# Kernel optimization log

Hardware: AMD Instinct MI355X
Metric: run time of the kernel (lower is better)

The kernel has to match this reference:

```python
"""Hybrid post-norm (DeepNorm) decoder trunk, DEPTH layers, causal.

Each layer (Conformer-style macaron with DeepNorm post-LayerNorm):
  x <- LN(alpha*x + 0.5*SwiGLU_1(x))
  x <- LN(alpha*x + HybridMixer(x))
  x <- LN(alpha*x + 0.5*SwiGLU_2(x))
HybridMixer: one combined input projection whose columns are partitioned among
three parallel head groups reading the same (already normalised) stream:
  A  Conformer conv module   (256 channels: GLU -> causal depthwise conv k=31 -> LN -> swish)
  B  forgetting attention    (4 heads x 64, cumulative log-forget-gate logit bias, no rotary)
  C  dilated sliding-window  (8 heads x 64, rotary, (window,dilation) in (128,1),(512,4),(2048,16),
                              branches merged by their softmax denominators)
Group outputs are concatenated (256+256+512 = D_MODEL) into one output projection.
Input x: (BATCH, SEQ, D_MODEL) float32. Output: (BATCH, SEQ, D_MODEL).
"""
import jax, jax.numpy as jnp
from jax import lax
import numpy as np

D_MODEL = 1024
BATCH = 4
SEQ = 4096
DEPTH = 2

HEAD_DIM = 64
CONV_CH = D_MODEL // 4
FOX_HEADS = (D_MODEL // 4) // HEAD_DIM
DIL_HEADS = (D_MODEL // 2) // HEAD_DIM
FOX_W = FOX_HEADS * HEAD_DIM
DIL_W = DIL_HEADS * HEAD_DIM
CONV_K = 31
DIL_CONFIGS = ((128, 1), (512, 4), (2048, 16))
BLK = 128
ROPE_THETA = 10000.0
D_FF = 2816
ALPHA = (2 * DEPTH) ** 0.25
BETA = (8 * DEPTH) ** -0.25
LN_EPS = 1e-5
FORGET_BIAS_CENTER = 3.0
IN_WIDTHS = (CONV_CH, CONV_CH, FOX_W, FOX_W, FOX_W, FOX_HEADS, DIL_W, DIL_W, DIL_W)
IN_COLS = sum(IN_WIDTHS)
SPLIT_POINTS = tuple(int(v) for v in np.cumsum(IN_WIDTHS)[:-1])


def layer_norm(x, g, b):
    xf = x.astype(jnp.float32)
    mu = jnp.mean(xf, axis=-1, keepdims=True)
    var = jnp.mean(jnp.square(xf - mu), axis=-1, keepdims=True)
    return ((xf - mu) * lax.rsqrt(var + LN_EPS)).astype(x.dtype) * g + b


def swiglu_ffn(x, w_in, w_out):
    gate, up = jnp.split(x @ w_in, 2, axis=-1)
    return (jax.nn.silu(gate) * up) @ w_out


def rope(t, positions):
    inv = 1.0 / (ROPE_THETA ** (jnp.arange(0, HEAD_DIM, 2, dtype=jnp.float32) / HEAD_DIM))
    ang = positions.astype(jnp.float32)[:, None] * inv[None, :]
    ang = jnp.concatenate([ang, ang], axis=-1)
    cos = jnp.cos(ang).astype(t.dtype)
    sin = jnp.sin(ang).astype(t.dtype)
    t1, t2 = jnp.split(t, 2, axis=-1)
    return t * cos + jnp.concatenate([-t2, t1], axis=-1) * sin


def conv_module(val, gate, conv_w, conv_b, g, b):
    u = val * jax.nn.sigmoid(gate)
    u = lax.conv_general_dilated(
        u, conv_w[:, None, :].astype(u.dtype), window_strides=(1,),
        padding=[(CONV_K - 1, 0)], dimension_numbers=('NWC', 'WIO', 'NWC'),
        feature_group_count=CONV_CH) + conv_b
    return jax.nn.silu(layer_norm(u, g, b))


def forgetting_attention(q, k, v, f_logit, f_bias):
    bsz, nh, s_len, dh = q.shape
    log_f = jax.nn.log_sigmoid((f_logit + f_bias).astype(jnp.float32))
    cum = jnp.cumsum(log_f, axis=1).transpose(0, 2, 1)
    nq = s_len // BLK
    qb = q.reshape(bsz, nh, nq, BLK, dh).transpose(2, 0, 1, 3, 4)
    cb = cum.reshape(bsz, nh, nq, BLK).transpose(2, 0, 1, 3)
    kpos = jnp.arange(s_len)
    scale = HEAD_DIM ** -0.5

    def block(args):
        qi, ci, start = args
        s = jnp.einsum('bhqe,bhke->bhqk', qi, k).astype(jnp.float32) * scale
        s = s + (ci[..., :, None] - cum[..., None, :])
        qpos = start + jnp.arange(BLK)
        s = jnp.where(kpos[None, :] <= qpos[:, None], s, -jnp.inf)
        p = jax.nn.softmax(s, axis=-1)
        return jnp.einsum('bhqk,bhke->bhqe', p.astype(v.dtype), v)

    out = lax.map(block, (qb, cb, jnp.arange(nq) * BLK))
    return out.transpose(1, 2, 0, 3, 4).reshape(bsz, nh, s_len, dh)


def dilated_branch(q, k, v, window, dilation):
    bsz, nh, s_len, dh = q.shape
    span = window // dilation
    seg = dilation * BLK
    s_pad = -(-s_len // seg) * seg
    m_len = s_pad // dilation
    nb = m_len // BLK

    def to_sub(t):
        t = jnp.pad(t, ((0, 0), (0, 0), (0, s_pad - s_len), (0, 0)))
        t = t.reshape(bsz, nh, m_len, dilation, dh).transpose(0, 1, 3, 2, 4)
        return t.reshape(bsz, nh, dilation, nb, BLK, dh)

    def with_prev(t):
        prev = jnp.pad(t, ((0, 0), (0, 0), (0, 0), (1, 0), (0, 0), (0, 0)))[:, :, :, :-1]
        return jnp.concatenate([prev, t], axis=4)

    qs = to_sub(q)
    kw = with_prev(to_sub(k))
    vw = with_prev(to_sub(v))
    s = jnp.einsum('bhrnqe,bhrnke->bhrnqk', qs, kw).astype(jnp.float32)
    qm = jnp.arange(nb)[:, None, None] * BLK + jnp.arange(BLK)[None, :, None]
    km = jnp.arange(nb)[:, None, None] * BLK + jnp.arange(2 * BLK)[None, None, :] - BLK
    dist = qm - km
    valid = (km >= 0) & (dist >= 0) & (dist <= span)
    s = jnp.where(valid, s, -jnp.inf)
    mx = jnp.max(s, axis=-1, keepdims=True)
    p = jnp.exp(s - mx)
    den = jnp.sum(p, axis=-1, keepdims=True)
    o = jnp.einsum('bhrnqk,bhrnke->bhrnqe', (p / den).astype(v.dtype), vw)
    lse = (mx + jnp.log(den))[..., 0]
    o = o.reshape(bsz, nh, dilation, m_len, dh).transpose(0, 1, 3, 2, 4)
    o = o.reshape(bsz, nh, s_pad, dh)[:, :, :s_len]
    lse = lse.reshape(bsz, nh, dilation, m_len).transpose(0, 1, 3, 2)
    lse = lse.reshape(bsz, nh, s_pad)[:, :, :s_len]
    return o, lse


def dilated_attention(q, k, v):
    branches = [dilated_branch(q, k, v, w, d) for w, d in DIL_CONFIGS]
    outs = jnp.stack([o for o, _ in branches], axis=0)
    lses = jnp.stack([l for _, l in branches], axis=0)
    wts = jax.nn.softmax(lses, axis=0)
    return jnp.einsum('nbhs,nbhse->bhse', wts.astype(outs.dtype), outs)


def hybrid_mixer(x, w_in, w_o, f_bias, conv_w, conv_b, conv_g, conv_beta, positions):
    bsz, s_len, _ = x.shape
    proj = x @ w_in
    a_val, a_gate, bq, bk, bv, bf, cq, ck, cv = jnp.split(proj, SPLIT_POINTS, axis=-1)

    def heads(t, nh):
        return t.reshape(bsz, s_len, nh, HEAD_DIM).transpose(0, 2, 1, 3)

    def merge(t):
        return t.transpose(0, 2, 1, 3).reshape(bsz, s_len, -1)

    y_a = conv_module(a_val, a_gate, conv_w, conv_b, conv_g, conv_beta)
    y_b = forgetting_attention(heads(bq, FOX_HEADS), heads(bk, FOX_HEADS),
                               heads(bv, FOX_HEADS), bf, f_bias)
    qc = rope(heads(cq, DIL_HEADS), positions) * (HEAD_DIM ** -0.5)
    kc = rope(heads(ck, DIL_HEADS), positions)
    y_c = dilated_attention(qc, kc, heads(cv, DIL_HEADS))
    y = jnp.concatenate([y_a, merge(y_b), merge(y_c)], axis=-1)
    return y @ w_o


def setup_inputs(seed: int = 0) -> dict:
    key = jax.random.key(seed)
    ks = jax.random.split(key, 12)
    f32 = jnp.float32
    x = jax.random.normal(ks[0], (BATCH, SEQ, D_MODEL), f32)
    w_in = jax.random.normal(ks[1], (DEPTH, D_MODEL, IN_COLS), f32) * D_MODEL ** -0.5
    w_o = jax.random.normal(ks[2], (DEPTH, D_MODEL, D_MODEL), f32) * (D_MODEL ** -0.5) * BETA
    forget_bias = FORGET_BIAS_CENTER + 0.5 * jax.random.normal(ks[3], (DEPTH, FOX_HEADS), f32)
    conv_w = jax.random.normal(ks[4], (DEPTH, CONV_K, CONV_CH), f32) * CONV_K ** -0.5
    conv_b = 0.02 * jax.random.normal(ks[5], (DEPTH, CONV_CH), f32)
    conv_ln_g = 1.0 + 0.02 * jax.random.normal(ks[6], (DEPTH, CONV_CH), f32)
    conv_ln_b = 0.02 * jax.random.normal(ks[7], (DEPTH, CONV_CH), f32)
    ffn_w_in = jax.random.normal(ks[8], (DEPTH, 2, D_MODEL, 2 * D_FF), f32) * D_MODEL ** -0.5
    ffn_w_out = jax.random.normal(ks[9], (DEPTH, 2, D_FF, D_MODEL), f32) * (D_FF ** -0.5) * BETA
    ln_g = 1.0 + 0.02 * jax.random.normal(ks[10], (DEPTH, 3, D_MODEL), f32)
    ln_b = 0.02 * jax.random.normal(ks[11], (DEPTH, 3, D_MODEL), f32)
    return {"x": x, "w_in": w_in, "w_o": w_o, "forget_bias": forget_bias,
            "conv_w": conv_w, "conv_b": conv_b, "conv_ln_g": conv_ln_g,
            "conv_ln_b": conv_ln_b, "ffn_w_in": ffn_w_in, "ffn_w_out": ffn_w_out,
            "ln_g": ln_g, "ln_b": ln_b}


def reference(x, w_in, w_o, forget_bias, conv_w, conv_b, conv_ln_g, conv_ln_b,
              ffn_w_in, ffn_w_out, ln_g, ln_b):
    positions = jnp.arange(x.shape[1])
    h = x
    for l in range(DEPTH):
        h = layer_norm(ALPHA * h + 0.5 * swiglu_ffn(h, ffn_w_in[l, 0], ffn_w_out[l, 0]),
                       ln_g[l, 0], ln_b[l, 0])
        h = layer_norm(ALPHA * h + hybrid_mixer(h, w_in[l], w_o[l], forget_bias[l], conv_w[l],
                                                conv_b[l], conv_ln_g[l], conv_ln_b[l], positions),
                       ln_g[l, 1], ln_b[l, 1])
        h = layer_norm(ALPHA * h + 0.5 * swiglu_ffn(h, ffn_w_in[l, 1], ffn_w_out[l, 1]),
                       ln_g[l, 2], ln_b[l, 2])
    return h
```

## Files before the change

### kernel.hip

```cpp
#include <hip/hip_runtime.h>
#include <hip/hip_cooperative_groups.h>
#include <cstdio>
#include <cstdint>
#include <cmath>
namespace cg = cooperative_groups;
namespace pg8 {
#define PG8_LAS __attribute__((address_space(3)))
typedef unsigned short bf16_t;
typedef short bf16x8 __attribute__((ext_vector_type(8)));
typedef float f32x4 __attribute__((ext_vector_type(4)));
typedef unsigned u32x4 __attribute__((ext_vector_type(4)));
constexpr int BM = 256, BK = 64, HALF = 128, HTB = HALF * BK * 2  , STAGE_BYTES = 8 * HTB, NXCD = 8, WGM = 8;

__host__ __device__ __forceinline__ int lds_byte(int r, int c) { const int st = (r >> 4) * 2 + (c >> 5), rr = r & 15, cc = c & 31, ob = rr * 64 + cc * 2; return st * 1024 + (ob ^ (((ob >> 9) & 1) << 5)); }
__host__ __device__ __forceinline__ void stage_rc(int b, int& R, int& C) { const int st = b / 1024, sb = b % 1024, swz = sb ^ (((sb >> 9) & 1) << 5); R = (st >> 1) * 16 + swz / 64; C = (st & 1) * 32 + (swz % 64) / 2; }
__host__ __device__ __forceinline__ int perm32(int rho) { const int n = rho >> 4, i = rho & 15; return 8 * (i >> 2) + 4 * n + (i & 3); }

struct Unit { int pm, pn; };
struct Gemm { const bf16_t* A; const bf16_t* Bt; int M, N, K; };

struct StaticOrder {
    int nM, nN, nwg, G, c;
    __host__ __device__ void init(int M, int N, int G_, int c_) { nM = M / BM; nN = N / BM; nwg = nM * nN; G = G_; c = c_; }
    __host__ __device__ bool next(int i, Unit& u) const {
// ... 116 lines not shown
    if constexpr (!ALIGN_EPI) { if (wr == 0) PG8_BAR; }
    PG8_BAR;
    if constexpr (Epi::AFTER_DRAIN) { E.fused(acc, cur, wr, wc, fr, fq, lds, wid, lane); S.done(cur); }
#undef PG8_SA
#undef PG8_SB
#undef PG8_STAGE
#undef PG8_LDA
#undef PG8_LDB
#undef PG8_MMA
#undef PG8_WAIT_V
#undef PG8_WAIT_L
#undef PG8_BAR
#undef PG8_SCHED
}
}

#define LAS __attribute__((address_space(3)))
typedef unsigned short bf16;
typedef short bf16x8 __attribute__((ext_vector_type(8)));
typedef short s16x4 __attribute__((ext_vector_type(4)));
typedef float f32x4 __attribute__((ext_vector_type(4)));
typedef float f32x16 __attribute__((ext_vector_type(16)));
typedef unsigned u32x4 __attribute__((ext_vector_type(4)));
typedef unsigned u32x2 __attribute__((ext_vector_type(2)));
typedef float f32x2_t __attribute__((ext_vector_type(2)));
typedef __bf16 bf16x2_t __attribute__((ext_vector_type(2)));

constexpr int NB = 4, SEQ = 4096, DM = 1024, MTOK = NB * SEQ, DFF = 2816, NPROJ = 2816, INCOLS = 2820;
constexpr float ALPHA = 1.41421356237309515f, LN_EPS = 1e-5f, LOG2E = 1.4426950408889634f;
constexpr size_t MiB = 1u << 20;
constexpr size_t WS_CTL = 0, WS_ROPE = 1 * MiB, WS_W1T = 2 * MiB, WS_W2T = 46 * MiB, WS_WINT = 68 * MiB, WS_WOT = 79 * MiB, WS_HB = 83 * MiB, WS_LGF = 115 * MiB,
                 WS_ACT = 116 * MiB, WS_AV = 116 * MiB, WS_AG = 124 * MiB, WS_BQ = 132 * MiB, WS_BK = 140 * MiB, WS_BVT = 148 * MiB, WS_CQ = 156 * MiB, WS_CK = 172 * MiB,
                 WS_CVT1 = 188 * MiB, WS_CVT4 = 204 * MiB, WS_CVT16 = 220 * MiB, WS_YCAT = 236 * MiB, WS_END = 268 * MiB;
constexpr int LDS_BYTES = 147456, LDS_MISC = 131072;
constexpr int NTHR = 512;
constexpr int CW_BAR = 4096;
#define XCD_BAR_WORDS 3456

__device__ __forceinline__ unsigned cvtpk(float lo, float hi) { f32x2_t v = {lo, hi}; bf16x2_t b = __builtin_convertvector(v, bf16x2_t); return __builtin_bit_cast(unsigned, b); }
__device__ __forceinline__ unsigned short f2bf(float f) { return (unsigned short)(cvtpk(f, 0.f) & 0xffffu); }
__device__ __forceinline__ float bf2f(unsigned short b) { return __builtin_bit_cast(float, (unsigned)b << 16); }
__device__ __forceinline__ float wave_sum(float v) {
#pragma unroll
    for (int o = 1; o < 64; o <<= 1) v += __shfl_xor(v, o);
    return v;
}
__device__ __forceinline__ float silu_f(float g) { return g * __builtin_amdgcn_rcpf(1.f + __expf(-g)); }
__device__ __forceinline__ float sigmoid_f(float g) { return __builtin_amdgcn_rcpf(1.f + __expf(-g)); }

struct EpiSwiGLU {
    static constexpr bool PERM = true, AFTER_DRAIN = false;
    bf16* O;
    __device__ __forceinline__ void operator()(const pg8::f32x4 (&acc)[2][2][4][2], const pg8::Unit& u, int wr, int wc, int fr, int fq) const {
        const int row0 = u.pm * 256 + wr * 64 + fr, col0 = u.pn * 128 + wc * 32 + 8 * fq;
#pragma unroll
        for (int ai = 0; ai < 2; ++ai)
#pragma unroll
            for (int m = 0; m < 4; ++m) {
                const pg8::f32x4 g0 = acc[ai][0][m][0], g1 = acc[ai][0][m][1], u0 = acc[ai][1][m][0], u1 = acc[ai][1][m][1];
                u32x4 w;
                w.x = pg8::cvt_pk_bf16(silu_f(g0[0]) * u0[0], silu_f(g0[1]) * u0[1]); w.y = pg8::cvt_pk_bf16(silu_f(g0[2]) * u0[2], silu_f(g0[3]) * u0[3]);
                w.z = pg8::cvt_pk_bf16(silu_f(g1[0]) * u1[0], silu_f(g1[1]) * u1[1]); w.w = pg8::cvt_pk_bf16(silu_f(g1[2]) * u1[2], silu_f(g1[3]) * u1[3]);
                *(u32x4*)(O + (size_t)(row0 + ai * 128 + m * 16) * DFF + col0) = w;
            }
    }
};
struct EpiResid {
// ... 22 lines not shown
    __device__ __forceinline__ void operator()(const pg8::f32x4 (&acc)[2][2][4][2], const pg8::Unit& u, int wr, int wc, int fr, int fq) const {
        const int pn = u.pn;
        const int rbase = u.pm * 256 + wr * 64;
        if (pn <= 3) {
#pragma unroll
            for (int ai = 0; ai < 2; ++ai)
#pragma unroll
                for (int m = 0; m < 4; ++m)
#pragma unroll
                    for (int bj = 0; bj < 2; ++bj) {
                        const int row = rbase + ai * 128 + m * 16 + fr, cl = bj * 128 + wc * 32 + 8 * fq;
                        const pg8::f32x4 v0 = acc[ai][bj][m][0], v1 = acc[ai][bj][m][1];
                        u32x4 w; w.x = pg8::cvt_pk_bf16(v0[0], v0[1]); w.y = pg8::cvt_pk_bf16(v0[2], v0[3]); w.z = pg8::cvt_pk_bf16(v1[0], v1[1]); w.w = pg8::cvt_pk_bf16(v1[2], v1[3]);
                        if (pn <= 1) { bf16* dst = (pn == 0 ? AV : AG) + (size_t)row * 256 + cl; *(u32x4*)dst = w; }
                        else { const int b = row >> 12, s = row & 4095, head = cl >> 6, dd = cl & 63;
                               bf16* dst = (pn == 2 ? BQ : BK) + ((size_t)((b * 4 + head) * 4096 + s)) * 64 + dd; *(u32x4*)dst = w; }
                    }
        } else if (pn == 4) {
#pragma unroll
            for (int ai = 0; ai < 2; ++ai)
#pragma unroll
                for (int m = 0; m < 4; ++m)
#pragma unroll
                    for (int bj = 0; bj < 2; ++bj) {
                        const int row = rbase + ai * 128 + m * 16 + fr, cl = bj * 128 + wc * 32 + 8 * fq;
                        const int b = row >> 12, s = row & 4095, head = cl >> 6, dd = cl & 63;
                        bf16* dst = BVT + ((size_t)((b * 4 + head) * 64 + dd)) * 4096 + s;
#pragma unroll
                        for (int n = 0; n < 2; ++n)
#pragma unroll
                            for (int e = 0; e < 4; ++e) dst[(size_t)(4 * n + e) * 4096] = f2bf(acc[ai][bj][m][n][e]);
                    }
        } else if (pn <= 8) {
            const bool isq = pn <= 6; const float sc = isq ? 0.125f : 1.0f; const int hb = ((pn - 5) & 1) * 4;
            bf16* base = isq ? CQ : CK;
#pragma unroll
            for (int ai = 0; ai < 2; ++ai)
#pragma unroll
                for (int m = 0; m < 4; ++m)
#pragma unroll
                    for (int bj = 0; bj < 2; ++bj) {
                        const int row = rbase + ai * 128 + m * 16 + fr, cl = bj * 128 + wc * 32 + 8 * fq;
                        const int b = row >> 12, s = row & 4095, head = hb + (cl >> 6), dd = cl & 63, i0 = dd >> 1;
                        const f32x4 c4 = *(const f32x4*)(rope + (size_t)s * 32 + i0), s4 = *(const f32x4*)(rope + 4096 * 32 + (size_t)s * 32 + i0);
                        const pg8::f32x4 v0 = acc[ai][bj][m][0], v1 = acc[ai][bj][m][1];
                        u32x4 w;
                        w.x = pg8::cvt_pk_bf16((v0[0] * c4[0] - v0[1] * s4[0]) * sc, (v0[1] * c4[0] + v0[0] * s4[0]) * sc);
                        w.y = pg8::cvt_pk_bf16((v0[2] * c4[1] - v0[3] * s4[1]) * sc, (v0[3] * c4[1] + v0[2] * s4[1]) * sc);
                        w.z = pg8::cvt_pk_bf16((v1[0] * c4[2] - v1[1] * s4[2]) * sc, (v1[1] * c4[2] + v1[0] * s4[2]) * sc);
                        w.w = pg8::cvt_pk_bf16((v1[2] * c4[3] - v1[3] * s4[3]) * sc, (v1[3] * c4[3] + v1[2] * s4[3]) * sc);
                        *(u32x4*)(base + ((size_t)((b * 8 + head) * 4096 + s)) * 64 + dd) = w;
                    }
        } else {
            const int hb = (pn - 9) * 4;
#pragma unroll
            for (int ai = 0; ai < 2; ++ai)
#pragma unroll
                for (int bj = 0; bj < 2; ++bj) {
                    const int cl = bj * 128 + wc * 32 + 8 * fq, head = hb + (cl >> 6), dd = cl & 63;
                    const int row_b = rbase + ai * 128, b = row_b >> 12, sb = row_b & 4095;
                    bf16* p1 = CVT1 + ((size_t)((b * 8 + head) * 64 + dd)) * 4096;
                    bf16* p4 = CVT4 + ((size_t)((b * 8 + head) * 64 + dd)) * 4096;
                    bf16* p16 = CVT16 + ((size_t)((b * 8 + head) * 64 + dd)) * 4096;
#pragma unroll
                    for (int n = 0; n < 2; ++n)
#pragma unroll
                        for (int e = 0; e < 4; ++e) {
// ... 79 lines not shown
        const float mean = wave_sum(s) * (1.f / DM); float s2 = 0.f;
#pragma unroll
        for (int j = 0; j < 4; ++j) { v[j] = v[j] - mean; s2 += (v[j][0] * v[j][0] + v[j][1] * v[j][1]) + (v[j][2] * v[j][2] + v[j][3] * v[j][3]); }
        const float rstd = 1.0f / sqrtf(wave_sum(s2) * (1.f / DM) + LN_EPS);
        f32x4 z = {0.f, 0.f, 0.f, 0.f};
#pragma unroll
        for (int j = 0; j < 4; ++j) {
            f32x4 o;
#pragma unroll
            for (int e = 0; e < 4; ++e) o[e] = v[j][e] * rstd * gv[j][e] + bv[j][e];
            *(f32x4*)(yr + 256 * j + 4 * lane) = o;
            u32x2 w; w.x = cvtpk(o[0], o[1]); w.y = cvtpk(o[2], o[3]);
            *(u32x2*)(HB + (size_t)row * DM + 256 * j + 4 * lane) = w;
            if (fgate) {
#pragma unroll
                for (int e = 0; e < 4; ++e) { const f32x4 wv = wf[256 * j + 4 * lane + e]; z = z + wv * o[e]; }
            }
        }
        if (fgate) {
            z[0] = wave_sum(z[0]); z[1] = wave_sum(z[1]); z[2] = wave_sum(z[2]); z[3] = wave_sum(z[3]);
            if (lane < 4) { const float zz = (lane == 0 ? z[0] : lane == 1 ? z[1] : lane == 2 ? z[2] : z[3]) + fbias[lane];
                const float ls = fminf(zz, 0.f) - log1pf(expf(-fabsf(zz)));
                lgf[(size_t)(((row >> 12) * 4 + lane)) * 4096 + (row & 4095)] = ls; }
        }
    }
    __syncthreads();
}

#define MFMA32(a, b, c) __builtin_amdgcn_mfma_f32_32x32x16_bf16((a), (b), (c), 0, 0, 0)
__device__ __forceinline__ bf16x8 pack8(const f32x16& x, int s) {
    u32x4 p; p.x = cvtpk(x[8 * s + 0], x[8 * s + 1]); p.y = cvtpk(x[8 * s + 2], x[8 * s + 3]); p.z = cvtpk(x[8 * s + 4], x[8 * s + 5]); p.w = cvtpk(x[8 * s + 6], x[8 * s + 7]);
    return __builtin_bit_cast(bf16x8, p);
}
constexpr int FK_OFF = 0, FV_OFF = 18432, FCUM_OFF = 36864, FSCR_OFF = 53248, KV_PITCH = 144;

__device__ __forceinline__ void fox_unit(LAS unsigned char* lds, int b, int head, int qb, const bf16* __restrict__ BQ, const bf16* __restrict__ BK, const bf16* __restrict__ BVT,
                                         const float* __restrict__ lgf, bf16* YCAT) {
    int tid_ = threadIdx.x; asm volatile("" : "+v"(tid_));
    const int tid = tid_, lane = tid & 63, wid = tid >> 6, r = lane & 31, h = lane >> 5;
    const int q0 = qb * 256, kend = q0 + 256, ntiles = kend / 64, bh = b * 4 + head;
    LAS float* cum = (LAS float*)(lds + FCUM_OFF); LAS float* scr = (LAS float*)(lds + FSCR_OFF);
    {
        const float* lf = lgf + (size_t)bh * 4096;
        float v[8];
        if (8 * tid < kend) { const f32x4 a0 = *(const f32x4*)(lf + 8 * tid), a1 = *(const f32x4*)(lf + 8 * tid + 4); v[0] = a0[0]; v[1] = a0[1]; v[2] = a0[2]; v[3] = a0[3]; v[4] = a1[0]; v[5] = a1[1]; v[6] = a1[2]; v[7] = a1[3]; }
        else {
#pragma unroll
            for (int j = 0; j < 8; ++j) v[j] = 0.f; }
#pragma unroll
        for (int j = 1; j < 8; ++j) v[j] += v[j - 1];
        const float total = v[7]; float t = total;
#pragma unroll
        for (int o = 1; o < 64; o <<= 1) { const float n = __shfl_up(t, o); if (lane >= o) t += n; }
        if (lane == 63) scr[wid] = t;
        __syncthreads();
        float woff = 0.f;
        for (int w = 0; w < wid; ++w) woff += scr[w];
        const float base = woff + t - total;
#pragma unroll
        for (int j = 0; j < 8; ++j) cum[8 * tid + j] = (base + v[j]) * LOG2E;
    }
    __syncthreads();
    const int qrow = q0 + 32 * wid + r;
    bf16x8 qf[4];
    { const bf16* qp = BQ + ((size_t)bh * 4096 + qrow) * 64 + 8 * h;
#pragma unroll
      for (int ks = 0; ks < 4; ++ks) qf[ks] = *(const bf16x8*)(qp + 16 * ks); }
    const float cq2 = cum[qrow];
    const int my_last = (q0 + 32 * wid + 31) >> 6;
    const float C1 = 0.125f * LOG2E;
    f32x16 o0, o1;
#pragma unroll
    for (int i = 0; i < 16; ++i) { o0[i] = 0.f; o1[i] = 0.f; }
    float m_run = -INFINITY, l_run = 0.f;
    const int srow = tid >> 3, sch = tid & 7;
    const bf16* kg = BK + ((size_t)bh * 4096 + srow) * 64 + sch * 8;
    const bf16* vg = BVT + ((size_t)bh * 64 + srow) * 4096 + sch * 8;
    const int soff = srow * KV_PITCH + sch * 16;
    u32x4 kreg = *(const u32x4*)kg, vreg = *(const u32x4*)vg;
    *(LAS u32x4*)(lds + FK_OFF + soff) = kreg; *(LAS u32x4*)(lds + FV_OFF + soff) = vreg;
    __syncthreads();
    for (int kt = 0; kt < ntiles; ++kt) {
        const int buf = kt & 1;
        if (kt + 1 < ntiles) { kreg = *(const u32x4*)(kg + (size_t)(kt + 1) * 4096); vreg = *(const u32x4*)(vg + (kt + 1) * 64); }
        if (kt <= my_last) {
            LAS unsigned char* Kb = lds + FK_OFF + buf * 9216; LAS unsigned char* Vb = lds + FV_OFF + buf * 9216;
            f32x16 st0, st1;
#pragma unroll
            for (int i = 0; i < 16; ++i) { st0[i] = 0.f; st1[i] = 0.f; }
#pragma unroll
            for (int ks = 0; ks < 4; ++ks) {
                const bf16x8 a0 = *(const LAS bf16x8*)(Kb + r * KV_PITCH + (16 * ks + 8 * h) * 2);
                const bf16x8 a1 = *(const LAS bf16x8*)(Kb + (32 + r) * KV_PITCH + (16 * ks + 8 * h) * 2);
                st0 = MFMA32(a0, qf[ks], st0); st1 = MFMA32(a1, qf[ks], st1);
            }
            const int kbase = kt * 64;
            const bool diag = (kbase + 63) > (q0 + 32 * wid);
            float mx = -INFINITY;
#pragma unroll
            for (int gq = 0; gq < 4; ++gq) {
                const f32x4 c0 = *(const LAS f32x4*)(cum + kbase + 8 * gq + 4 * h), c1 = *(const LAS f32x4*)(cum + kbase + 32 + 8 * gq + 4 * h);
#pragma unroll
                for (int e = 0; e < 4; ++e) {
                    const int i = 4 * gq + e, key0 = kbase + 8 * gq + 4 * h + e;
                    float x0 = st0[i] * C1 + (cq2 - c0[e]), x1 = st1[i] * C1 + (cq2 - c1[e]);
                    if (diag) { if (key0 > qrow) x0 = -INFINITY; if (key0 + 32 > qrow) x1 = -INFINITY; }
                    st0[i] = x0; st1[i] = x1; mx = fmaxf(mx, fmaxf(x0, x1));
                }
            }
            mx = fmaxf(mx, __shfl_xor(mx, 32));
            const float m_new = fmaxf(m_run, mx);
            const float al = exp2f(m_run - m_new);
            float ps = 0.f;
#pragma unroll
            for (int i = 0; i < 16; ++i) { st0[i] = exp2f(st0[i] - m_new); st1[i] = exp2f(st1[i] - m_new); ps += st0[i] + st1[i]; o0[i] *= al; o1[i] *= al; }
            l_run = l_run * al + ps; m_run = m_new;
#pragma unroll
            for (int s2 = 0; s2 < 2; ++s2) {
                const bf16x8 p0 = pack8(st0, s2), p1 = pack8(st1, s2);
#pragma unroll
                for (int ds = 0; ds < 2; ++ds) {
                    const LAS unsigned char* vr = Vb + (32 * ds + r) * KV_PITCH;
                    const s16x4 lo0 = *(const LAS s16x4*)(vr + (16 * s2 + 4 * h) * 2), hi0 = *(const LAS s16x4*)(vr + (16 * s2 + 8 + 4 * h) * 2);
                    const s16x4 lo1 = *(const LAS s16x4*)(vr + (32 + 16 * s2 + 4 * h) * 2), hi1 = *(const LAS s16x4*)(vr + (32 + 16 * s2 + 8 + 4 * h) * 2);
                    const bf16x8 va0 = __builtin_shufflevector(lo0, hi0, 0, 1, 2, 3, 4, 5, 6, 7), va1 = __builtin_shufflevector(lo1, hi1, 0, 1, 2, 3, 4, 5, 6, 7);
                    if (ds == 0) { o0 = MFMA32(va0, p0, o0); o0 = MFMA32(va1, p1, o0); } else { o1 = MFMA32(va0, p0, o1); o1 = MFMA32(va1, p1, o1); }
                }
            }
        }
        if (kt + 1 < ntiles) { *(LAS u32x4*)(lds + FK_OFF + (buf ^ 1) * 9216 + soff) = kreg; *(LAS u32x4*)(lds + FV_OFF + (buf ^ 1) * 9216 + soff) = vreg; }
        __syncthreads();
    }
    const float lt = l_run + __shfl_xor(l_run, 32), inv = 1.0f / lt;
    bf16* yo = YCAT + ((size_t)(b * 4096 + qrow)) * DM + 256 + head * 64 + 4 * h;
#pragma unroll
    for (int gq = 0; gq < 4; ++gq) {
        u32x2 w0, w1;
        w0.x = cvtpk(o0[4 * gq] * inv, o0[4 * gq + 1] * inv); w0.y = cvtpk(o0[4 * gq + 2] * inv, o0[4 * gq + 3] * inv);
        w1.x = cvtpk(o1[4 * gq] * inv, o1[4 * gq + 1] * inv); w1.y = cvtpk(o1[4 * gq + 2] * inv, o1[4 * gq + 3] * inv);
        *(u32x2*)(yo + 8 * gq) = w0; *(u32x2*)(yo + 32 + 8 * gq) = w1;
    }
}

__device__ __forceinline__ void dil_unit(int b, int head, int blk, const bf16* __restrict__ CQ, const bf16* __restrict__ CK, const bf16* __restrict__ CVT1, const bf16* __restrict__ CVT4,
                                         const bf16* __restrict__ CVT16, bf16* YCAT) {
    int tid_ = threadIdx.x; asm volatile("" : "+v"(tid_));
    const int tid = tid_, lane = tid & 63, wid = tid >> 6, r = lane & 31, h = lane >> 5;
    const int t0 = blk * 512, bh = b * 8 + head;
    for (int gi = 0; gi < 2; ++gi) {
        const int rr = 2 * wid + gi, pq = t0 + rr + 16 * r;
        bf16x8 qf[4];
        { const bf16* qp = CQ + ((size_t)bh * 4096 + pq) * 64 + 8 * h;
#pragma unroll
          for (int ks = 0; ks < 4; ++ks) qf[ks] = *(const bf16x8*)(qp + 16 * ks); }
        f32x16 o0, o1;
#pragma unroll
        for (int i = 0; i < 16; ++i) { o0[i] = 0.f; o1[i] = 0.f; }
        float m_run = -INFINITY, l_run = 0.f;
        for (int br = 0; br < 3; ++br) {
            const int lgd = 2 * br, d = 1 << lgd, res = rr & (d - 1), nsubidx = 4096 >> lgd;
            const bf16* VT = (br == 0 ? CVT1 : br == 1 ? CVT4 : CVT16) + (size_t)bh * 64 * 4096 + (size_t)res * nsubidx;
            const int mq0 = (t0 + rr) >> lgd, ms0 = (mq0 - 128) & ~3, last = mq0 + (496 >> lgd), nsub = ((last - ms0) >> 5) + 1;
            const int mq = pq >> lgd;
            for (int sub = 0; sub < nsub; ++sub) {
                const int msk = ms0 + 32 * sub;
                if (msk + 31 < 0) continue;
                int pos = (msk + r) * d + res; pos = pos < 0 ? 0 : (pos > 4095 ? 4095 : pos);
                const bf16* kp = CK + ((size_t)bh * 4096 + pos) * 64 + 8 * h;
                bf16x8 ka[4];
#pragma unroll
                for (int ks = 0; ks < 4; ++ks) ka[ks] = *(const bf16x8*)(kp + 16 * ks);
                bf16x8 va[2][2];
#pragma unroll
                for (int s2 = 0; s2 < 2; ++s2) {
                    int c0 = msk + 16 * s2 + 4 * h, c1 = c0 + 8;
                    c0 = (c0 < 0 || c0 >= nsubidx) ? 0 : c0; c1 = (c1 < 0 || c1 >= nsubidx) ? 0 : c1;
#pragma unroll
                    for (int ds = 0; ds < 2; ++ds) {
                        const bf16* vp = VT + (size_t)(32 * ds + r) * 4096;
                        const s16x4 lo = *(const s16x4*)(vp + c0), hi = *(const s16x4*)(vp + c1);
                        va[s2][ds] = __builtin_shufflevector(lo, hi, 0, 1, 2, 3, 4, 5, 6, 7);
                    }
                }
                f32x16 st;
#pragma unroll
                for (int i = 0; i < 16; ++i) st[i] = 0.f;
#pragma unroll
                for (int ks = 0; ks < 4; ++ks) st = MFMA32(ka[ks], qf[ks], st);
                float mx = -INFINITY;
#pragma unroll
                for (int i = 0; i < 16; ++i) {
                    const int mk = msk + (i & 3) + 8 * (i >> 2) + 4 * h, dist = mq - mk;
                    const bool valid = (mk >= 0) && (dist >= 0) && (dist <= 128);
                    const float x = valid ? st[i] * LOG2E : -INFINITY;
                    st[i] = x; mx = fmaxf(mx, x);
                }
                mx = fmaxf(mx, __shfl_xor(mx, 32));
                const float m_new = fmaxf(m_run, mx);
                const float m_use = (m_new == -INFINITY) ? 0.f : m_new;
                const float al = exp2f(m_run - m_use);
                float ps = 0.f;
#pragma unroll
                for (int i = 0; i < 16; ++i) { st[i] = exp2f(st[i] - m_use); ps += st[i]; o0[i] *= al; o1[i] *= al; }
                l_run = l_run * al + ps; m_run = m_new;
#pragma unroll
                for (int s2 = 0; s2 < 2; ++s2) {
                    const bf16x8 p = pack8(st, s2);
                    o0 = MFMA32(va[s2][0], p, o0); o1 = MFMA32(va[s2][1], p, o1);
                }
            }
        }
        const float lt = l_run + __shfl_xor(l_run, 32), inv = 1.0f / lt;
        bf16* yo = YCAT + ((size_t)(b * 4096 + pq)) * DM + 512 + head * 64 + 4 * h;
#pragma unroll
        for (int gq = 0; gq < 4; ++gq) {
            u32x2 w0, w1;
            w0.x = cvtpk(o0[4 * gq] * inv, o0[4 * gq + 1] * inv); w0.y = cvtpk(o0[4 * gq + 2] * inv, o0[4 * gq + 3] * inv);
            w1.x = cvtpk(o1[4 * gq] * inv, o1[4 * gq + 1] * inv); w1.y = cvtpk(o1[4 * gq + 2] * inv, o1[4 * gq + 3] * inv);
            *(u32x2*)(yo + 8 * gq) = w0; *(u32x2*)(yo + 32 + 8 * gq) = w1;
        }
    }
}

__device__ __forceinline__ void conv_unit(LAS unsigned char* lds, int b, int tile, const bf16* __restrict__ AV, const bf16* __restrict__ AG, const float* __restrict__ cw,
                                          const float* __restrict__ cb, const float* __restrict__ cg_, const float* __restrict__ cbeta, bf16* YCAT) {
    int tid_ = threadIdx.x; asm volatile("" : "+v"(tid_));
    const int tid = tid_, lane = tid & 63, wid = tid >> 6;
    const int t0 = tile * 32;
    LAS float* u = (LAS float*)lds;
    LAS float* co = (LAS float*)(lds + 63488);
    for (int c = tid; c < 62 * 32; c += NTHR) {
        const int tt = c >> 5, ch = (c & 31) * 8, t = t0 - 30 + tt;
        float uv[8];
        if (t >= 0) {
            const size_t off = ((size_t)(b * 4096 + t)) * 256 + ch;
            const u32x4 vv = *(const u32x4*)(AV + off), gg = *(const u32x4*)(AG + off);
#pragma unroll
            for (int j = 0; j < 4; ++j) {
                const unsigned vw = vv[j], gw = gg[j];
                const float v0 = __builtin_bit_cast(float, vw << 16), v1 = __builtin_bit_cast(float, vw & 0xffff0000u);
                const float g0 = __builtin_bit_cast(float, gw << 16), g1 = __builtin_bit_cast(float, gw & 0xffff0000u);
                uv[2 * j] = v0 * sigmoid_f(g0); uv[2 * j + 1] = v1 * sigmoid_f(g1);
            }
        } else {
#pragma unroll
            for (int j = 0; j < 8; ++j) uv[j] = 0.f;
        }
        *(LAS f32x4*)(u + tt * 256 + ch) = (f32x4){uv[0], uv[1], uv[2], uv[3]};
        *(LAS f32x4*)(u + tt * 256 + ch + 4) = (f32x4){uv[4], uv[5], uv[6], uv[7]};
    }
    const int ch = tid & 255, half = tid >> 8;
    float w[31];
#pragma unroll
// ... 150 lines not shown
                    pg8::StaticOrder S; S.init(MTOK, DM, G, bx);
                    EpiResid E{(l == 0 && j == 0) ? a.x : (const float*)H, H, 0.5f};
#ifndef NO_G2
                    pg8::gemm_phase<EpiResid, pg8::StaticOrder, true, true>(lds, g, S, E);
#endif
                }
                GSYNC();
            } else {
                {
                    pg8::Gemm g{HB, (const bf16*)(ws + WS_WINT) + (size_t)l * NPROJ * 1024, MTOK, NPROJ, DM};
                    pg8::StaticOrder S; S.init(MTOK, NPROJ, G, bx);
                    EpiProj E{AV, AG, BQ, BK, BVT, CQ, CK, CVT1, CVT4, CVT16, rope};
                    for (int r_ = 0; r_ < G3_REPS; ++r_) pg8::gemm_phase<EpiProj, pg8::StaticOrder, true, true>(lds, g, S, E);
                }
                GSYNC();
                {
                    LAS int* itemw = (LAS int*)(lds + LDS_MISC);
                    for (int rep = 0; rep < MIX_REPS; ++rep) {
                    const int lo = rep == 0 ? 0 : MIX2_LO, hi = rep == 0 ? 1024 : MIX2_HI;
                    if (rep) grid.sync();
                    for (;;) {
                        __syncthreads();
                        if (tid == 0) *itemw = (int)atomicAdd(ctl + l + 8 * rep, 1u) + lo;
                        __syncthreads();
                        const int it = *itemw;
                        if (it >= hi) break;
                        if (it < 256) { const int qb = 15 - (it >> 4), bhh = it & 15;
#ifndef NO_FOX
 fox_unit(lds, bhh >> 2, bhh & 3, qb, BQ, BK, BVT, lgf, YCAT);
#endif
 }
                        else if (it < 512) { const int q = it - 256;
#ifndef NO_DIL
 dil_unit(q >> 6, (q >> 3) & 7, q & 7, CQ, CK, CVT1, CVT4, CVT16, YCAT);
#endif
 }
                        else { const int q = it - 512;
#ifndef NO_CONV
 conv_unit(lds, q >> 7, q & 127, AV, AG, a.conv_w + (size_t)l * 31 * 256, a.conv_b + l * 256, a.conv_g + l * 256, a.conv_beta + l * 256, YCAT);
#endif
 }
                    }
                    }
                }
                GSYNC();
                {
                    pg8::Gemm g{YCAT, (const bf16*)(ws + WS_WOT) + (size_t)l * 1024 * 1024, MTOK, DM, DM};
                    pg8::StaticOrder S; S.init(MTOK, DM, G, bx);
                    EpiResid E{(const float*)H, H, 1.0f};
#ifndef NO_G4
                    pg8::gemm_phase<EpiResid, pg8::StaticOrder, true, true>(lds, g, S, E);
#endif
                }
                GSYNC();
            }
#ifndef NO_LN
            ln_phase(H, HB, a.ln_g + (size_t)(l * 3 + j) * DM, a.ln_b + (size_t)(l * 3 + j) * DM, j == 0, a.w_in + (size_t)l * 1024 * INCOLS, a.fbias + l * 4, lgf, lds);
#endif
            if (!(l == 1 && j == 2)) GSYNC();
        }
    }
}

extern "C" void kernel_launch(void* const* d_in, const int* in_sizes, int n_in, void* d_out, int out_size, void* d_ws, size_t ws_size, hipStream_t stream) {
    static int grid_blocks = 0;
    if (grid_blocks == 0) {
        if (n_in != 12 || out_size != MTOK * DM || ws_size < WS_END) { fprintf(stderr, "kernel_launch: unexpected problem (n_in %d out %d ws %zu)\n", n_in, out_size, ws_size); grid_blocks = -1; return; }
// ... 17 lines not shown
```

Measured before the change: 2.430 ms.

## Restructure dilated and forgetting attention inner loops with branch-split merging

```diff
diff --git a/kernel.hip b/kernel.hip
--- a/kernel.hip
+++ b/kernel.hip
@@ -172,7 +172,7 @@
 constexpr size_t WS_CTL = 0, WS_ROPE = 1 * MiB, WS_W1T = 2 * MiB, WS_W2T = 46 * MiB, WS_WINT = 68 * MiB, WS_WOT = 79 * MiB, WS_HB = 83 * MiB, WS_LGF = 115 * MiB,
                  WS_ACT = 116 * MiB, WS_AV = 116 * MiB, WS_AG = 124 * MiB, WS_BQ = 132 * MiB, WS_BK = 140 * MiB, WS_BVT = 148 * MiB, WS_CQ = 156 * MiB, WS_CK = 172 * MiB,
                  WS_CVT1 = 188 * MiB, WS_CVT4 = 204 * MiB, WS_CVT16 = 220 * MiB, WS_YCAT = 236 * MiB, WS_END = 268 * MiB;
-constexpr int LDS_BYTES = 147456, LDS_MISC = 131072;
+constexpr int LDS_BYTES = 147456, LDS_MISC = 135168;
 constexpr int NTHR = 512;
 constexpr int CW_BAR = 4096;
 #define XCD_BAR_WORDS 3456
@@ -261,7 +261,7 @@
                             for (int e = 0; e < 4; ++e) dst[(size_t)(4 * n + e) * 4096] = f2bf(acc[ai][bj][m][n][e]);
                     }
         } else if (pn <= 8) {
-            const bool isq = pn <= 6; const float sc = isq ? 0.125f : 1.0f; const int hb = ((pn - 5) & 1) * 4;
+            const bool isq = pn <= 6; const float sc = isq ? 0.125f * LOG2E : 1.0f;   const int hb = ((pn - 5) & 1) * 4;
             bf16* base = isq ? CQ : CK;
 #pragma unroll
             for (int ai = 0; ai < 2; ++ai)
@@ -407,7 +407,107 @@
     u32x4 p; p.x = cvtpk(x[8 * s + 0], x[8 * s + 1]); p.y = cvtpk(x[8 * s + 2], x[8 * s + 3]); p.z = cvtpk(x[8 * s + 4], x[8 * s + 5]); p.w = cvtpk(x[8 * s + 6], x[8 * s + 7]);
     return __builtin_bit_cast(bf16x8, p);
 }
+__device__ __forceinline__ float ex2(float x) { return __builtin_amdgcn_exp2f(x); }
+#define PAIR(v, p) ((f32x2_t){(v)[2 * (p)], (v)[2 * (p) + 1]})
+__device__ __forceinline__ void softmax_step(f32x16& st, f32x16& o0, f32x16& o1, float& m_run, float& l_run) {
+    float mx = fmaxf(fmaxf(st[0], st[1]), fmaxf(st[2], st[3]));
+#pragma unroll
+    for (int i = 4; i < 16; i += 2) mx = fmaxf(mx, fmaxf(st[i], st[i + 1]));
+    mx = fmaxf(mx, __shfl_xor(mx, 32));
+    const float m_new = fmaxf(m_run, mx);
+    if (__any(m_new > m_run)) {
+        const float al = ex2(m_run - m_new);
+        const f32x2_t al2 = {al, al};
+#pragma unroll
+        for (int p = 0; p < 8; ++p) {
+            const f32x2_t a = PAIR(o0, p) * al2, c = PAIR(o1, p) * al2;
+            o0[2 * p] = a[0]; o0[2 * p + 1] = a[1]; o1[2 * p] = c[0]; o1[2 * p + 1] = c[1];
+        }
+        l_run *= al; m_run = m_new;
+    }
+    const f32x2_t mm = {m_run, m_run};
+    f32x2_t ps = {0.f, 0.f};
+#pragma unroll
+    for (int p = 0; p < 8; ++p) {
+        const f32x2_t d = PAIR(st, p) - mm;
+        f32x2_t e; e[0] = ex2(d[0]); e[1] = ex2(d[1]);
+        ps = ps + e; st[2 * p] = e[0]; st[2 * p + 1] = e[1];
+    }
+    l_run += ps[0] + ps[1];
+}
+
 constexpr int FK_OFF = 0, FV_OFF = 18432, FCUM_OFF = 36864, FSCR_OFF = 53248, KV_PITCH = 144;
+
+template <bool DIAG>
+__device__ __forceinline__ void fox_tile(LAS unsigned char* Kb, LAS unsigned char* Vb, const LAS float* cumk, const bf16x8 (&qf)[4], float cq2, int kbase, int qrow, int r, int h,
+                                         f32x16& o0, f32x16& o1, float& m_run, float& l_run) {
+    f32x16 st0, st1;
+#pragma unroll
+    for (int i = 0; i < 16; ++i) { st0[i] = 0.f; st1[i] = 0.f; }
+#pragma unroll
+    for (int ks = 0; ks < 4; ++ks) {
+        const bf16x8 a0 = *(const LAS bf16x8*)(Kb + r * KV_PITCH + (16 * ks + 8 * h) * 2);
+        const bf16x8 a1 = *(const LAS bf16x8*)(Kb + (32 + r) * KV_PITCH + (16 * ks + 8 * h) * 2);
+        st0 = MFMA32(a0, qf[ks], st0); st1 = MFMA32(a1, qf[ks], st1);
+    }
+    const float C1 = 0.125f * LOG2E;
+    const f32x2_t c1v = {C1, C1}, cqv = {cq2, cq2};
+#pragma unroll
+    for (int gq = 0; gq < 4; ++gq) {
+        const f32x4 c0 = *(const LAS f32x4*)(cumk + 8 * gq + 4 * h), c1 = *(const LAS f32x4*)(cumk + 32 + 8 * gq + 4 * h);
+#pragma unroll
+        for (int pp = 0; pp < 2; ++pp) {
+            const int p = 2 * gq + pp;
+            const f32x2_t b0 = cqv - (f32x2_t){c0[2 * pp], c0[2 * pp + 1]}, b1 = cqv - (f32x2_t){c1[2 * pp], c1[2 * pp + 1]};
+            f32x2_t x0 = PAIR(st0, p) * c1v + b0, x1 = PAIR(st1, p) * c1v + b1;
+            if (DIAG) {
+                const int key0 = kbase + 8 * gq + 4 * h + 2 * pp;
+                if (key0 > qrow) x0[0] = -INFINITY; if (key0 + 1 > qrow) x0[1] = -INFINITY;
+                if (key0 + 32 > qrow) x1[0] = -INFINITY; if (key0 + 33 > qrow) x1[1] = -INFINITY;
+            }
+            st0[2 * p] = x0[0]; st0[2 * p + 1] = x0[1]; st1[2 * p] = x1[0]; st1[2 * p + 1] = x1[1];
+        }
+    }
+    {
+        float mx = fmaxf(fmaxf(st0[0], st0[1]), fmaxf(st1[0], st1[1]));
+#pragma unroll
+        for (int i = 2; i < 16; i += 2) mx = fmaxf(mx, fmaxf(fmaxf(st0[i], st0[i + 1]), fmaxf(st1[i], st1[i + 1])));
+        mx = fmaxf(mx, __shfl_xor(mx, 32));
+        const float m_new = fmaxf(m_run, mx);
+        if (__any(m_new > m_run)) {
+            const float al = ex2(m_run - m_new);
+            const f32x2_t al2 = {al, al};
+#pragma unroll
+            for (int p = 0; p < 8; ++p) {
+                const f32x2_t a = PAIR(o0, p) * al2, c = PAIR(o1, p) * al2;
+                o0[2 * p] = a[0]; o0[2 * p + 1] = a[1]; o1[2 * p] = c[0]; o1[2 * p + 1] = c[1];
+            }
+            l_run *= al; m_run = m_new;
+        }
+        const f32x2_t mm = {m_run, m_run};
+        f32x2_t ps = {0.f, 0.f};
+#pragma unroll
+        for (int p = 0; p < 8; ++p) {
+            const f32x2_t d0 = PAIR(st0, p) - mm, d1 = PAIR(st1, p) - mm;
+            f32x2_t e0, e1; e0[0] = ex2(d0[0]); e0[1] = ex2(d0[1]); e1[0] = ex2(d1[0]); e1[1] = ex2(d1[1]);
+            ps = ps + e0; ps = ps + e1;
+            st0[2 * p] = e0[0]; st0[2 * p + 1] = e0[1]; st1[2 * p] = e1[0]; st1[2 * p + 1] = e1[1];
+        }
+        l_run += ps[0] + ps[1];
+    }
+#pragma unroll
+    for (int s2 = 0; s2 < 2; ++s2) {
+        const bf16x8 p0 = pack8(st0, s2), p1 = pack8(st1, s2);
+#pragma unroll
+        for (int ds = 0; ds < 2; ++ds) {
+            const LAS unsigned char* vr = Vb + (32 * ds + r) * KV_PITCH;
+            const s16x4 lo0 = *(const LAS s16x4*)(vr + (16 * s2 + 4 * h) * 2), hi0 = *(const LAS s16x4*)(vr + (16 * s2 + 8 + 4 * h) * 2);
+            const s16x4 lo1 = *(const LAS s16x4*)(vr + (32 + 16 * s2 + 4 * h) * 2), hi1 = *(const LAS s16x4*)(vr + (32 + 16 * s2 + 8 + 4 * h) * 2);
+            const bf16x8 va0 = __builtin_shufflevector(lo0, hi0, 0, 1, 2, 3, 4, 5, 6, 7), va1 = __builtin_shufflevector(lo1, hi1, 0, 1, 2, 3, 4, 5, 6, 7);
+            if (ds == 0) { o0 = MFMA32(va0, p0, o0); o0 = MFMA32(va1, p1, o0); } else { o1 = MFMA32(va0, p0, o1); o1 = MFMA32(va1, p1, o1); }
+        }
+    }
+}
 
 __device__ __forceinline__ void fox_unit(LAS unsigned char* lds, int b, int head, int qb, const bf16* __restrict__ BQ, const bf16* __restrict__ BK, const bf16* __restrict__ BVT,
                                          const float* __restrict__ lgf, bf16* YCAT) {
@@ -443,7 +543,6 @@
       for (int ks = 0; ks < 4; ++ks) qf[ks] = *(const bf16x8*)(qp + 16 * ks); }
     const float cq2 = cum[qrow];
     const int my_last = (q0 + 32 * wid + 31) >> 6;
-    const float C1 = 0.125f * LOG2E;
     f32x16 o0, o1;
 #pragma unroll
     for (int i = 0; i < 16; ++i) { o0[i] = 0.f; o1[i] = 0.f; }
@@ -452,59 +551,21 @@
     const bf16* kg = BK + ((size_t)bh * 4096 + srow) * 64 + sch * 8;
     const bf16* vg = BVT + ((size_t)bh * 64 + srow) * 4096 + sch * 8;
     const int soff = srow * KV_PITCH + sch * 16;
-    u32x4 kreg = *(const u32x4*)kg, vreg = *(const u32x4*)vg;
+    u32x4 kreg = *(const u32x4*)(kg + (size_t)(ntiles - 1) * 4096), vreg = *(const u32x4*)(vg + (ntiles - 1) * 64);
     *(LAS u32x4*)(lds + FK_OFF + soff) = kreg; *(LAS u32x4*)(lds + FV_OFF + soff) = vreg;
     __syncthreads();
-    for (int kt = 0; kt < ntiles; ++kt) {
-        const int buf = kt & 1;
-        if (kt + 1 < ntiles) { kreg = *(const u32x4*)(kg + (size_t)(kt + 1) * 4096); vreg = *(const u32x4*)(vg + (kt + 1) * 64); }
+    int buf = 0;
+    for (int kt = ntiles - 1; kt >= 0; --kt) {
+        if (kt > 0) { kreg = *(const u32x4*)(kg + (size_t)(kt - 1) * 4096); vreg = *(const u32x4*)(vg + (kt - 1) * 64); }
         if (kt <= my_last) {
             LAS unsigned char* Kb = lds + FK_OFF + buf * 9216; LAS unsigned char* Vb = lds + FV_OFF + buf * 9216;
-            f32x16 st0, st1;
-#pragma unroll
-            for (int i = 0; i < 16; ++i) { st0[i] = 0.f; st1[i] = 0.f; }
-#pragma unroll
-            for (int ks = 0; ks < 4; ++ks) {
-                const bf16x8 a0 = *(const LAS bf16x8*)(Kb + r * KV_PITCH + (16 * ks + 8 * h) * 2);
-                const bf16x8 a1 = *(const LAS bf16x8*)(Kb + (32 + r) * KV_PITCH + (16 * ks + 8 * h) * 2);
-                st0 = MFMA32(a0, qf[ks], st0); st1 = MFMA32(a1, qf[ks], st1);
-            }
             const int kbase = kt * 64;
-            const bool diag = (kbase + 63) > (q0 + 32 * wid);
-            float mx = -INFINITY;
-#pragma unroll
-            for (int gq = 0; gq < 4; ++gq) {
-                const f32x4 c0 = *(const LAS f32x4*)(cum + kbase + 8 * gq + 4 * h), c1 = *(const LAS f32x4*)(cum + kbase + 32 + 8 * gq + 4 * h);
-#pragma unroll
-                for (int e = 0; e < 4; ++e) {
-                    const int i = 4 * gq + e, key0 = kbase + 8 * gq + 4 * h + e;
-                    float x0 = st0[i] * C1 + (cq2 - c0[e]), x1 = st1[i] * C1 + (cq2 - c1[e]);
-                    if (diag) { if (key0 > qrow) x0 = -INFINITY; if (key0 + 32 > qrow) x1 = -INFINITY; }
-                    st0[i] = x0; st1[i] = x1; mx = fmaxf(mx, fmaxf(x0, x1));
-                }
-            }
-            mx = fmaxf(mx, __shfl_xor(mx, 32));
-            const float m_new = fmaxf(m_run, mx);
-            const float al = exp2f(m_run - m_new);
-            float ps = 0.f;
-#pragma unroll
-            for (int i = 0; i < 16; ++i) { st0[i] = exp2f(st0[i] - m_new); st1[i] = exp2f(st1[i] - m_new); ps += st0[i] + st1[i]; o0[i] *= al; o1[i] *= al; }
-            l_run = l_run * al + ps; m_run = m_new;
-#pragma unroll
-            for (int s2 = 0; s2 < 2; ++s2) {
-                const bf16x8 p0 = pack8(st0, s2), p1 = pack8(st1, s2);
-#pragma unroll
-                for (int ds = 0; ds < 2; ++ds) {
-                    const LAS unsigned char* vr = Vb + (32 * ds + r) * KV_PITCH;
-                    const s16x4 lo0 = *(const LAS s16x4*)(vr + (16 * s2 + 4 * h) * 2), hi0 = *(const LAS s16x4*)(vr + (16 * s2 + 8 + 4 * h) * 2);
-                    const s16x4 lo1 = *(const LAS s16x4*)(vr + (32 + 16 * s2 + 4 * h) * 2), hi1 = *(const LAS s16x4*)(vr + (32 + 16 * s2 + 8 + 4 * h) * 2);
-                    const bf16x8 va0 = __builtin_shufflevector(lo0, hi0, 0, 1, 2, 3, 4, 5, 6, 7), va1 = __builtin_shufflevector(lo1, hi1, 0, 1, 2, 3, 4, 5, 6, 7);
-                    if (ds == 0) { o0 = MFMA32(va0, p0, o0); o0 = MFMA32(va1, p1, o0); } else { o1 = MFMA32(va0, p0, o1); o1 = MFMA32(va1, p1, o1); }
-                }
-            }
-        }
-        if (kt + 1 < ntiles) { *(LAS u32x4*)(lds + FK_OFF + (buf ^ 1) * 9216 + soff) = kreg; *(LAS u32x4*)(lds + FV_OFF + (buf ^ 1) * 9216 + soff) = vreg; }
+            if ((kbase + 63) > (q0 + 32 * wid)) fox_tile<true>(Kb, Vb, cum + kbase, qf, cq2, kbase, qrow, r, h, o0, o1, m_run, l_run);
+            else fox_tile<false>(Kb, Vb, cum + kbase, qf, cq2, kbase, qrow, r, h, o0, o1, m_run, l_run);
+        }
+        if (kt > 0) { *(LAS u32x4*)(lds + FK_OFF + (buf ^ 1) * 9216 + soff) = kreg; *(LAS u32x4*)(lds + FV_OFF + (buf ^ 1) * 9216 + soff) = vreg; }
         __syncthreads();
+        buf ^= 1;
     }
     const float lt = l_run + __shfl_xor(l_run, 32), inv = 1.0f / lt;
     bf16* yo = YCAT + ((size_t)(b * 4096 + qrow)) * DM + 256 + head * 64 + 4 * h;
@@ -517,83 +578,116 @@
     }
 }
 
-__device__ __forceinline__ void dil_unit(int b, int head, int blk, const bf16* __restrict__ CQ, const bf16* __restrict__ CK, const bf16* __restrict__ CVT1, const bf16* __restrict__ CVT4,
-                                         const bf16* __restrict__ CVT16, bf16* YCAT) {
+constexpr int DO_OFF = 0, DM_OFF = 131072, DL_OFF = 133120;
+__device__ __forceinline__ int dswz(int p) { return (p & ~31) | ((p ^ (p >> 4)) & 31); }
+
+struct DilFrag { bf16x8 ka[4]; bf16x8 va[2][2]; };
+__device__ __forceinline__ void dil_load(DilFrag& f, const bf16* __restrict__ CKh, const bf16* __restrict__ VT, int msk, int lgd, int res, int nsubidx, int r, int h) {
+    int pos = ((msk + r) << lgd) + res; pos = pos < 0 ? 0 : (pos > 4095 ? 4095 : pos);
+    const bf16* kp = CKh + (size_t)pos * 64 + 8 * h;
+#pragma unroll
+    for (int ks = 0; ks < 4; ++ks) f.ka[ks] = *(const bf16x8*)(kp + 16 * ks);
+#pragma unroll
+    for (int s2 = 0; s2 < 2; ++s2) {
+        int c0 = msk + 16 * s2 + 4 * h, c1 = c0 + 8;
+        c0 = (c0 < 0 || c0 >= nsubidx) ? 0 : c0; c1 = (c1 < 0 || c1 >= nsubidx) ? 0 : c1;
+#pragma unroll
+        for (int ds = 0; ds < 2; ++ds) {
+            const bf16* vp = VT + (size_t)(32 * ds + r) * 4096;
+            const s16x4 lo = *(const s16x4*)(vp + c0), hi = *(const s16x4*)(vp + c1);
+            f.va[s2][ds] = __builtin_shufflevector(lo, hi, 0, 1, 2, 3, 4, 5, 6, 7);
+        }
+    }
+}
+template <int MODE>
+__device__ __forceinline__ void dil_tile(const DilFrag& f, const bf16x8 (&qf)[4], int r, int h, f32x16& o0, f32x16& o1, float& m_run, float& l_run) {
+    f32x16 st;
+#pragma unroll
+    for (int i = 0; i < 16; ++i) st[i] = 0.f;
+#pragma unroll
+    for (int ks = 0; ks < 4; ++ks) st = MFMA32(f.ka[ks], qf[ks], st);
+    if (MODE != 0) {
+#pragma unroll
+        for (int i = 0; i < 16; ++i) {
+            const int cr = (i & 3) + 8 * (i >> 2) + 4 * h;
+            const bool valid = (MODE == 1) ? (cr <= r) : (cr >= r);
+            st[i] = valid ? st[i] : -INFINITY;
+        }
+    }
+    softmax_step(st, o0, o1, m_run, l_run);
+#pragma unroll
+    for (int s2 = 0; s2 < 2; ++s2) {
+        const bf16x8 p = pack8(st, s2);
+        o0 = MFMA32(f.va[s2][0], p, o0); o1 = MFMA32(f.va[s2][1], p, o1);
+    }
+}
+
+__device__ __forceinline__ void dil_unit(LAS unsigned char* lds, int b, int head, int blk, const bf16* __restrict__ CQ, const bf16* __restrict__ CK, const bf16* __restrict__ CVT1,
+                                         const bf16* __restrict__ CVT4, const bf16* __restrict__ CVT16, bf16* YCAT) {
     int tid_ = threadIdx.x; asm volatile("" : "+v"(tid_));
     const int tid = tid_, lane = tid & 63, wid = tid >> 6, r = lane & 31, h = lane >> 5;
     const int t0 = blk * 512, bh = b * 8 + head;
-    for (int gi = 0; gi < 2; ++gi) {
-        const int rr = 2 * wid + gi, pq = t0 + rr + 16 * r;
-        bf16x8 qf[4];
-        { const bf16* qp = CQ + ((size_t)bh * 4096 + pq) * 64 + 8 * h;
-#pragma unroll
-          for (int ks = 0; ks < 4; ++ks) qf[ks] = *(const bf16x8*)(qp + 16 * ks); }
-        f32x16 o0, o1;
-#pragma unroll
-        for (int i = 0; i < 16; ++i) { o0[i] = 0.f; o1[i] = 0.f; }
-        float m_run = -INFINITY, l_run = 0.f;
-        for (int br = 0; br < 3; ++br) {
-            const int lgd = 2 * br, d = 1 << lgd, res = rr & (d - 1), nsubidx = 4096 >> lgd;
-            const bf16* VT = (br == 0 ? CVT1 : br == 1 ? CVT4 : CVT16) + (size_t)bh * 64 * 4096 + (size_t)res * nsubidx;
-            const int mq0 = (t0 + rr) >> lgd, ms0 = (mq0 - 128) & ~3, last = mq0 + (496 >> lgd), nsub = ((last - ms0) >> 5) + 1;
-            const int mq = pq >> lgd;
-            for (int sub = 0; sub < nsub; ++sub) {
-                const int msk = ms0 + 32 * sub;
-                if (msk + 31 < 0) continue;
-                int pos = (msk + r) * d + res; pos = pos < 0 ? 0 : (pos > 4095 ? 4095 : pos);
-                const bf16* kp = CK + ((size_t)bh * 4096 + pos) * 64 + 8 * h;
-                bf16x8 ka[4];
-#pragma unroll
-                for (int ks = 0; ks < 4; ++ks) ka[ks] = *(const bf16x8*)(kp + 16 * ks);
-                bf16x8 va[2][2];
-#pragma unroll
-                for (int s2 = 0; s2 < 2; ++s2) {
-                    int c0 = msk + 16 * s2 + 4 * h, c1 = c0 + 8;
-                    c0 = (c0 < 0 || c0 >= nsubidx) ? 0 : c0; c1 = (c1 < 0 || c1 >= nsubidx) ? 0 : c1;
-#pragma unroll
-                    for (int ds = 0; ds < 2; ++ds) {
-                        const bf16* vp = VT + (size_t)(32 * ds + r) * 4096;
-                        const s16x4 lo = *(const s16x4*)(vp + c0), hi = *(const s16x4*)(vp + c1);
-                        va[s2][ds] = __builtin_shufflevector(lo, hi, 0, 1, 2, 3, 4, 5, 6, 7);
+    LAS float* OL = (LAS float*)(lds + DO_OFF); LAS float* ML = (LAS float*)(lds + DM_OFF); LAS float* LL = (LAS float*)(lds + DL_OFF);
+    const bf16* CKh = CK + (size_t)bh * 4096 * 64;
+    for (int bi = 0; bi < 3; ++bi) {
+        const int lgd = 4 - 2 * bi, d = 1 << lgd, nsubidx = 4096 >> lgd;
+        const bf16* VTb = (bi == 0 ? CVT16 : bi == 1 ? CVT4 : CVT1) + (size_t)bh * 64 * 4096;
+        for (int gi = 0; gi < 2; ++gi) {
+            const int g = 2 * wid + gi, res = g & (d - 1), mb = g >> lgd;
+            const int mq0 = (t0 >> lgd) + 32 * mb, ms0 = mq0 - 128;
+            const int pos = ((mq0 + r) << lgd) + res, posl = pos - t0;
+            const bf16* VT = VTb + (size_t)res * nsubidx;
+            bf16x8 qf[4];
+            { const bf16* qp = CQ + ((size_t)bh * 4096 + pos) * 64 + 8 * h;
+#pragma unroll
+              for (int ks = 0; ks < 4; ++ks) qf[ks] = *(const bf16x8*)(qp + 16 * ks); }
+            f32x16 o0, o1;
+#pragma unroll
+            for (int i = 0; i < 16; ++i) { o0[i] = 0.f; o1[i] = 0.f; }
+            float m_run = -INFINITY, l_run = 0.f;
+            DilFrag fa, fb;
+            dil_load(fa, CKh, VT, ms0 + 128, lgd, res, nsubidx, r, h);
+            dil_load(fb, CKh, VT, ms0 + 96, lgd, res, nsubidx, r, h);
+            dil_tile<1>(fa, qf, r, h, o0, o1, m_run, l_run);
+            dil_load(fa, CKh, VT, ms0 + 64, lgd, res, nsubidx, r, h);
+            if (ms0 + 96 >= 0) dil_tile<0>(fb, qf, r, h, o0, o1, m_run, l_run);
+            dil_load(fb, CKh, VT, ms0 + 32, lgd, res, nsubidx, r, h);
+            if (ms0 + 64 >= 0) dil_tile<0>(fa, qf, r, h, o0, o1, m_run, l_run);
+            dil_load(fa, CKh, VT, ms0, lgd, res, nsubidx, r, h);
+            if (ms0 + 32 >= 0) dil_tile<0>(fb, qf, r, h, o0, o1, m_run, l_run);
+            if (ms0 >= 0) dil_tile<2>(fa, qf, r, h, o0, o1, m_run, l_run);
+            const float lt = l_run + __shfl_xor(l_run, 32);
+            const int sidx = dswz(posl);
+            if (bi == 0) {
+                ML[posl] = m_run; LL[posl] = lt;
+#pragma unroll
+                for (int i = 0; i < 16; ++i) { const int dd = (i & 3) + 8 * (i >> 2) + 4 * h; OL[dd * 512 + sidx] = o0[i]; OL[(32 + dd) * 512 + sidx] = o1[i]; }
+            } else {
+                const float m_old = ML[posl], l_old = LL[posl];
+                const float m_new = fmaxf(m_old, m_run), a_old = ex2(m_old - m_new), a_new = ex2(m_run - m_new);
+                const float l_new = l_old * a_old + lt * a_new;
+                if (bi == 1) {
+                    ML[posl] = m_new; LL[posl] = l_new;
+#pragma unroll
+                    for (int i = 0; i < 16; ++i) { const int dd = (i & 3) + 8 * (i >> 2) + 4 * h;
+                        OL[dd * 512 + sidx] = OL[dd * 512 + sidx] * a_old + o0[i] * a_new; OL[(32 + dd) * 512 + sidx] = OL[(32 + dd) * 512 + sidx] * a_old + o1[i] * a_new; }
+                } else {
+                    const float inv = 1.0f / l_new, s_old = a_old * inv, s_new = a_new * inv;
+#pragma unroll
+                    for (int i = 0; i < 16; ++i) { const int dd = (i & 3) + 8 * (i >> 2) + 4 * h;
+                        o0[i] = OL[dd * 512 + sidx] * s_old + o0[i] * s_new; o1[i] = OL[(32 + dd) * 512 + sidx] * s_old + o1[i] * s_new; }
+                    bf16* yo = YCAT + ((size_t)(b * 4096 + pos)) * DM + 512 + head * 64 + 4 * h;
+#pragma unroll
+                    for (int gq = 0; gq < 4; ++gq) {
+                        u32x2 w0, w1;
+                        w0.x = cvtpk(o0[4 * gq], o0[4 * gq + 1]); w0.y = cvtpk(o0[4 * gq + 2], o0[4 * gq + 3]);
+                        w1.x = cvtpk(o1[4 * gq], o1[4 * gq + 1]); w1.y = cvtpk(o1[4 * gq + 2], o1[4 * gq + 3]);
+                        *(u32x2*)(yo + 8 * gq) = w0; *(u32x2*)(yo + 32 + 8 * gq) = w1;
                     }
                 }
-                f32x16 st;
-#pragma unroll
-                for (int i = 0; i < 16; ++i) st[i] = 0.f;
-#pragma unroll
-                for (int ks = 0; ks < 4; ++ks) st = MFMA32(ka[ks], qf[ks], st);
-                float mx = -INFINITY;
-#pragma unroll
-                for (int i = 0; i < 16; ++i) {
-                    const int mk = msk + (i & 3) + 8 * (i >> 2) + 4 * h, dist = mq - mk;
-                    const bool valid = (mk >= 0) && (dist >= 0) && (dist <= 128);
-                    const float x = valid ? st[i] * LOG2E : -INFINITY;
-                    st[i] = x; mx = fmaxf(mx, x);
-                }
-                mx = fmaxf(mx, __shfl_xor(mx, 32));
-                const float m_new = fmaxf(m_run, mx);
-                const float m_use = (m_new == -INFINITY) ? 0.f : m_new;
-                const float al = exp2f(m_run - m_use);
-                float ps = 0.f;
-#pragma unroll
-                for (int i = 0; i < 16; ++i) { st[i] = exp2f(st[i] - m_use); ps += st[i]; o0[i] *= al; o1[i] *= al; }
-                l_run = l_run * al + ps; m_run = m_new;
-#pragma unroll
-                for (int s2 = 0; s2 < 2; ++s2) {
-                    const bf16x8 p = pack8(st, s2);
-                    o0 = MFMA32(va[s2][0], p, o0); o1 = MFMA32(va[s2][1], p, o1);
-                }
             }
         }
-        const float lt = l_run + __shfl_xor(l_run, 32), inv = 1.0f / lt;
-        bf16* yo = YCAT + ((size_t)(b * 4096 + pq)) * DM + 512 + head * 64 + 4 * h;
-#pragma unroll
-        for (int gq = 0; gq < 4; ++gq) {
-            u32x2 w0, w1;
-            w0.x = cvtpk(o0[4 * gq] * inv, o0[4 * gq + 1] * inv); w0.y = cvtpk(o0[4 * gq + 2] * inv, o0[4 * gq + 3] * inv);
-            w1.x = cvtpk(o1[4 * gq] * inv, o1[4 * gq + 1] * inv); w1.y = cvtpk(o1[4 * gq + 2] * inv, o1[4 * gq + 3] * inv);
-            *(u32x2*)(yo + 8 * gq) = w0; *(u32x2*)(yo + 32 + 8 * gq) = w1;
-        }
+        __syncthreads();
     }
 }
 
@@ -810,7 +904,7 @@
  }
                         else if (it < 512) { const int q = it - 256;
 #ifndef NO_DIL
- dil_unit(q >> 6, (q >> 3) & 7, q & 7, CQ, CK, CVT1, CVT4, CVT16, YCAT);
+ dil_unit(lds, q >> 6, (q >> 3) & 7, q & 7, CQ, CK, CVT1, CVT4, CVT16, YCAT);
 #endif
  }
                         else { const int q = it - 512;
```

New measurement: 2.121 ms. 1.15x faster.
